# Kernel tuning notes

Measured on AMD Instinct MI355X. Metric: run time of the kernel, lower is better.

Reference implementation:

```python
"""Hybrid streaming-encoder trunk: DEPTH layers, each = [parallel gated token mixers (GLA || stick-breaking)] + [squared-ReLU MLP],
both sub-layers wrapped in sandwich RMSNorm and adaLN (shift/scale/gate) conditioning on a per-sequence vector c.

Inputs:  x (BATCH, SEQ, D_MODEL) float32, c (BATCH, D_MODEL) float32, stacked per-layer weights (leading dim DEPTH).
Output:  (BATCH, SEQ, D_MODEL).
"""
import jax, jax.numpy as jnp
from jax import lax
import numpy as np

D_MODEL = 2048
BATCH = 4
SEQ = 2048
DEPTH = 4

CHUNK = 64
Q_BLOCK = 128
GLA_HEADS = 4
GLA_DK = D_MODEL // 2 // GLA_HEADS
GLA_DV = D_MODEL // GLA_HEADS
GLA_K = GLA_HEADS * GLA_DK
GLA_V = GLA_HEADS * GLA_DV
GLA_GATE_RANK = 16
GLA_GATE_TAU = 16.0
SB_HEADS = 16
SB_DH = D_MODEL // SB_HEADS
SB_W = SB_HEADS * SB_DH
D_FF = 4 * D_MODEL
EPS = 1e-6
IN_SPLITS = (GLA_K, GLA_K, GLA_V, GLA_V, GLA_GATE_RANK, SB_W, SB_W, SB_W, D_MODEL, D_MODEL)
IN_COLS = GLA_K * 2 + GLA_V * 2 + GLA_GATE_RANK + SB_W * 3 + D_MODEL * 2


def rmsnorm(x, gain):
    xf = x.astype(jnp.float32)
    y = xf * lax.rsqrt(jnp.mean(xf * xf, axis=-1, keepdims=True) + EPS)
    return (y * gain.astype(jnp.float32)).astype(x.dtype)


def gla_branch(q, k, v, r, a_low, w_gate_up, b_gate, gn_gain):
    """Chunk-causal gated linear attention. q,k: (B,S,GLA_K); v,r: (B,S,GLA_V); a_low: (B,S,RANK).
    Every frame of chunk c reads the gated state after chunk c:
      S_c = diag(prod_{j in c} alpha_j) S_{c-1} + sum_{s in c} diag(prod_{j>s, j in c} alpha_j) k_s^T v_s,   o_t = q_t S_c."""
    B, S, _ = q.shape
    nc = S // CHUNK
    log_a = jax.nn.log_sigmoid((a_low @ w_gate_up + b_gate).astype(jnp.float32)) / GLA_GATE_TAU

    def heads(t, d):
        return t.astype(jnp.float32).reshape(B, nc, CHUNK, GLA_HEADS, d).transpose(1, 0, 3, 2, 4)

    qh = heads(q, GLA_DK) * (GLA_DK ** -0.5)
    kh = heads(k, GLA_DK)
    vh = heads(v, GLA_DV)
    gh = heads(log_a, GLA_DK)

    def step(state, inp):
        qc, kc, vc, gc = inp
        g = jnp.cumsum(gc, axis=2)
        g_tot = g[:, :, -1:, :]
        kv = jnp.einsum('bhck,bhcv->bhkv', kc * jnp.exp(g_tot - g), vc)
        state = jnp.exp(g_tot[:, :, 0, :, None]) * state + kv
        out = jnp.einsum('bhck,bhkv->bhcv', qc, state)
        return state, out

    s0 = jnp.zeros((B, GLA_HEADS, GLA_DK, GLA_DV), jnp.float32)
    _, o = lax.scan(step, s0, (qh, kh, vh, gh))
    o = o.transpose(1, 0, 3, 2, 4).reshape(B, S, GLA_HEADS, GLA_DV).astype(q.dtype)
    o = rmsnorm(o, gn_gain).reshape(B, S, GLA_V)
    return o * jax.nn.silu(r)


def sb_branch(q, k, v):
    """Stick-breaking attention, strictly causal, no positional encoding. q,k,v: (B,S,SB_W).
    A[t,s] = sigmoid(z_ts) * prod_{s<j<t} (1 - sigmoid(z_tj)), z = q.k/sqrt(d), computed in log space."""
    B, S, _ = q.shape

    def heads(t):
        return t.reshape(B, S, SB_HEADS, SB_DH).transpose(0, 2, 1, 3)

    qh, kh, vh = heads(q), heads(k), heads(v)
    scale = SB_DH ** -0.5
    outs = []
    for blk in range(S // Q_BLOCK):
        q0 = blk * Q_BLOCK
        end = q0 + Q_BLOCK
        qb = qh[:, :, q0:end]
        kb = kh[:, :, :end]
        vb = vh[:, :, :end]
        z = jnp.einsum('bhqd,bhkd->bhqk', qb, kb).astype(jnp.float32) * scale
        t_idx = q0 + jnp.arange(Q_BLOCK)[:, None]
        s_idx = jnp.arange(end)[None, :]
        past = s_idx < t_idx
        log_beta = jax.nn.log_sigmoid(z)
        log_1mb = jnp.where(past, jax.nn.log_sigmoid(-z), 0.0)
        after = lax.cumsum(log_1mb, axis=3, reverse=True) - log_1mb
        w = jnp.where(past, jnp.exp(log_beta + after), 0.0)
        outs.append(jnp.einsum('bhqk,bhkd->bhqd', w.astype(vb.dtype), vb))
    o = jnp.concatenate(outs, axis=2)
    return o.transpose(0, 2, 1, 3).reshape(B, S, SB_W)


def setup_inputs(seed: int = 0) -> dict:
    key = jax.random.key(seed)
    ks = jax.random.split(key, 16)
    L, D = DEPTH, D_MODEL

    def nrm(k, shape, fan_in):
        return jax.random.normal(k, shape, jnp.float32) * (fan_in ** -0.5)

    def gain(k, shape):
        return 1.0 + 0.05 * jax.random.normal(k, shape, jnp.float32)

    return {
        "x": jax.random.normal(ks[0], (BATCH, SEQ, D), jnp.float32),
        "c": jax.random.normal(ks[1], (BATCH, D), jnp.float32),
        "w_ada": nrm(ks[2], (L, D, 6 * D), D),
        "b_ada": 0.02 * jax.random.normal(ks[3], (L, 6 * D), jnp.float32),
        "norm_gains": gain(ks[4], (L, 4, D)),
        "w_in": nrm(ks[5], (L, D, IN_COLS), D),
        "w_gate_up": nrm(ks[6], (L, GLA_GATE_RANK, GLA_K), GLA_GATE_RANK),
        "b_gate": 0.1 * jax.random.normal(ks[7], (L, GLA_K), jnp.float32),
        "gla_norm_gain": gain(ks[8], (L, GLA_HEADS, GLA_DV)),
        "w_gla_o": nrm(ks[9], (L, GLA_V, D), GLA_V),
        "w_sb_o": nrm(ks[10], (L, SB_W, D), SB_W),
        "w_out": nrm(ks[11], (L, D, D), D),
        "w_ff1": nrm(ks[12], (L, D, D_FF), D),
        "w_ff2": nrm(ks[13], (L, D_FF, D), D_FF),
    }


def reference(x, c, w_ada, b_ada, norm_gains, w_in, w_gate_up, b_gate, gla_norm_gain,
              w_gla_o, w_sb_o, w_out, w_ff1, w_ff2):
    split_idx = [int(i) for i in np.cumsum(IN_SPLITS)[:-1]]
    c_act = jax.nn.silu(c)
    for l in range(DEPTH):
        mod = (c_act @ w_ada[l] + b_ada[l])[:, None, :]
        sh1, sc1, g1, sh2, sc2, g2 = jnp.split(mod, 6, axis=-1)
        ng = norm_gains[l]

        h = rmsnorm(x, ng[0]) * (1.0 + sc1) + sh1
        proj = h @ w_in[l]
        (q_a, k_a, v_a, r_a, a_low, q_b, k_b, v_b,
         gate_a, gate_b) = jnp.split(proj, split_idx, axis=-1)
        y_a = gla_branch(q_a, k_a, v_a, r_a, a_low, w_gate_up[l], b_gate[l], gla_norm_gain[l]) @ w_gla_o[l]
        y_b = sb_branch(q_b, k_b, v_b) @ w_sb_o[l]
        mixed = jax.nn.sigmoid(gate_a) * y_a + jax.nn.sigmoid(gate_b) * y_b
        x = x + g1 * rmsnorm(mixed @ w_out[l], ng[1])

        h = rmsnorm(x, ng[2]) * (1.0 + sc2) + sh2
        f = jnp.square(jax.nn.relu(h @ w_ff1[l])) @ w_ff2[l]
        x = x + g2 * rmsnorm(f, ng[3])
    return x
```

## Files before the change

### kernel.hip

```cpp
#include <hip/hip_runtime.h>
#include <cstdio>
#include <cstdint>

#ifndef N_LAUNCHES
#define N_LAUNCHES 1
#endif
#ifndef FAST_GEMM
#define FAST_GEMM 31
#endif
#ifndef FAST_GLA
#define FAST_GLA 1
#endif
#ifndef FAST_SB
#define FAST_SB 1
#endif

#define GAS __attribute__((address_space(1)))
#define LAS __attribute__((address_space(3)))
typedef unsigned short bf16;
typedef float f32x4 __attribute__((ext_vector_type(4)));
typedef float f32x2 __attribute__((ext_vector_type(2)));
typedef float f32x16 __attribute__((ext_vector_type(16)));
typedef short bf16x8 __attribute__((ext_vector_type(8)));
typedef unsigned v4u __attribute__((ext_vector_type(4)));
typedef unsigned v2u __attribute__((ext_vector_type(2)));
typedef GAS unsigned gu32;
#define RLX_AGENT __ATOMIC_RELAXED, __HIP_MEMORY_SCOPE_AGENT
#define LDS_WAIT() asm volatile("s_waitcnt lgkmcnt(0)" ::: "memory")
#define VM_WAIT() asm volatile("s_waitcnt vmcnt(0)" ::: "memory")

constexpr int DM = 2048, NB = 4, SEQ = 2048, DEPTH = 4, MTOK = NB * SEQ;
constexpr int GH = 4, GDK = 256, GDV = 512, GK = 1024, GV = 2048, RANK = 16, SH = 16, SDH = 128, DFF = 8192, INCOLS = 16400;
constexpr int C_QA = 0, C_KA = 1024, C_VA = 2048, C_RA = 4096, C_AL = 6144, C_QB = 6160, C_KB = 8208, C_VB = 10256, C_GA = 12304, C_GB = 14352;
constexpr float EPS = 1e-6f;
constexpr int NWAVES = 8, NTHR = 512;

constexpr size_t MiB = 1u << 20;
constexpr size_t WS_CTL = 0, CTL_ZERO_BYTES = 1 * MiB;
constexpr size_t WS_MOD = 1 * MiB;
constexpr size_t WS_WA = 2 * MiB;
constexpr size_t WS_DEC = 3 * MiB;
constexpr size_t WS_W = 4 * MiB;
constexpr size_t WL_IN = 0, WL_GO = 64 * MiB, WL_SO = 72 * MiB, WL_OUT = 80 * MiB, WL_FF1 = 88 * MiB, WL_FF2 = 120 * MiB, WL_STRIDE = 152 * MiB;
constexpr size_t WS_H = 612 * MiB;
constexpr size_t WS_PROJ = 644 * MiB;
constexpr size_t WS_QA = WS_PROJ, WS_RA = WS_QA + 16 * MiB, WS_QB = WS_RA + 32 * MiB, WS_KB = WS_QB + 32 * MiB, WS_GA = WS_KB + 32 * MiB, WS_GB = WS_GA + 32 * MiB,
                 WS_KAT = WS_GB + 32 * MiB, WS_VAT = WS_KAT + 16 * MiB, WS_VBT = WS_VAT + 32 * MiB;
constexpr size_t WS_F1 = WS_PROJ;
constexpr size_t WS_GT = 900 * MiB;
constexpr size_t WS_OG = 916 * MiB, WS_GIN = 948 * MiB, WS_SBO = 980 * MiB;
constexpr size_t WS_TMP = 1012 * MiB;
constexpr size_t WS_MIX = 1076 * MiB;
constexpr size_t WS_M2 = 1108 * MiB;
constexpr size_t WS_END = 1172 * MiB;
static_assert(WS_VBT + 32 * MiB == 900 * MiB, "proj map");

constexpr int CW_TMO = 0, CW_CODE = 1, CW_BAR = 4096;
constexpr int RING_BYTES = 131072, LDSCTL_OFF = RING_BYTES, MISC_OFF = LDSCTL_OFF + 320, LDS_BYTES = 147456;

__device__ __forceinline__ float bf2f(unsigned b) { return __uint_as_float(b << 16); }
__device__ __forceinline__ unsigned f2bf(float f) { unsigned u = __float_as_uint(f); return (u + 0x7fffu + ((u >> 16) & 1u)) >> 16; }
// ... 409 lines not shown
        }
        __syncthreads();
    }
}

__device__ __forceinline__ int win_src_col(int d) {
    if (d < 1024) return C_QA + d;
    if (d < 3072) return C_RA + d - 1024;
    if (d < 5120) return C_QB + d - 3072;
    if (d < 7168) return C_KB + d - 5120;
    if (d < 9216) return C_GA + d - 7168;
    if (d < 11264) return C_GB + d - 9216;
    if (d < 12288) return C_KA + d - 11264;
    if (d < 14336) return C_VA + d - 12288;
    return C_VB + d - 14336;
}
__device__ __forceinline__ void tr_item(const float* src, int lds_, bf16* dst, int ldd, LAS float* scr, int lane) {
#pragma unroll 8
    for (int i = 0; i < 32; ++i) { const int kk = 2 * i + (lane >> 5); scr[kk * 33 + (lane & 31)] = src[(size_t)kk * lds_ + (lane & 31)]; }
    LDS_WAIT(); asm volatile("" ::: "memory");
    const int c = lane & 7;
#pragma unroll
    for (int j = 0; j < 4; ++j) { const int n = (lane >> 3) + 8 * j; const LAS float* s = scr + (8 * c) * 33 + n;
        v4u o; o.x = pk2(s[0 * 33], s[1 * 33]); o.y = pk2(s[2 * 33], s[3 * 33]); o.z = pk2(s[4 * 33], s[5 * 33]); o.w = pk2(s[6 * 33], s[7 * 33]);
        *(v4u*)(dst + (size_t)n * ldd + 8 * c) = o; }
    LDS_WAIT(); asm volatile("" ::: "memory");
}
__device__ __forceinline__ void p0_transposes(Frame& F) {
    LAS float* scr = (LAS float*)(F.lds + F.wave * 16384);
    const int gw = F.bx * NWAVES + F.wave, ngw = F.G * NWAVES, lane = F.lane;
    constexpr int I_IN = 32 * 512, I_SQ = 32 * 64, I_F1 = 32 * 256, I_F2 = 128 * 64, I_L = I_IN + 3 * I_SQ + I_F1 + I_F2;
    for (int it = gw; it < DEPTH * I_L; it += ngw) {
        const int l = it / I_L; int r = it % I_L; unsigned char* wl = F.ws + WS_W + (size_t)l * WL_STRIDE;
        if (r < I_IN) { const int kb = r / 512, d0 = (r % 512) * 32;
            tr_item(F.w_in + (size_t)l * DM * INCOLS + (size_t)(kb * 64) * INCOLS + win_src_col(d0), INCOLS, (bf16*)(wl + WL_IN) + (size_t)d0 * DM + kb * 64, DM, scr, lane); continue; }
        r -= I_IN;
        if (r < I_SQ) { const int kb = r / 64, n0 = (r % 64) * 32;
            tr_item(F.w_go + (size_t)l * DM * DM + (size_t)(kb * 64) * DM + n0, DM, (bf16*)(wl + WL_GO) + (size_t)n0 * DM + kb * 64, DM, scr, lane); continue; }
        r -= I_SQ;
        if (r < I_SQ) { const int kb = r / 64, n0 = (r % 64) * 32;
            tr_item(F.w_so + (size_t)l * DM * DM + (size_t)(kb * 64) * DM + n0, DM, (bf16*)(wl + WL_SO) + (size_t)n0 * DM + kb * 64, DM, scr, lane); continue; }
        r -= I_SQ;
        if (r < I_SQ) { const int kb = r / 64, n0 = (r % 64) * 32;
            tr_item(F.w_out + (size_t)l * DM * DM + (size_t)(kb * 64) * DM + n0, DM, (bf16*)(wl + WL_OUT) + (size_t)n0 * DM + kb * 64, DM, scr, lane); continue; }
        r -= I_SQ;
        if (r < I_F1) { const int kb = r / 256, n0 = (r % 256) * 32;
            tr_item(F.w_ff1 + (size_t)l * DM * DFF + (size_t)(kb * 64) * DFF + n0, DFF, (bf16*)(wl + WL_FF1) + (size_t)n0 * DM + kb * 64, DM, scr, lane); continue; }
        r -= I_F1;
        { const int kb = r / 64, n0 = (r % 64) * 32;
            tr_item(F.w_ff2 + (size_t)l * DFF * DM + (size_t)(kb * 64) * DM + n0, DM, (bf16*)(wl + WL_FF2) + (size_t)n0 * DFF + kb * 64, DFF, scr, lane); }
    }
}

__device__ __forceinline__ void row_load(const float* p, int lane, f32x4 (&v)[8]) {
#pragma unroll
    for (int j = 0; j < 8; ++j) v[j] = *(const f32x4*)(p + 256 * j + 4 * lane);
}
__device__ __forceinline__ float row_rstd(const f32x4 (&v)[8]) {
    float s = 0.f;
#pragma unroll
    for (int j = 0; j < 8; ++j) s += (v[j].x * v[j].x + v[j].y * v[j].y) + (v[j].z * v[j].z + v[j].w * v[j].w);
    return rsqrtf(wave_sum(s) * (1.f / DM) + EPS);
}
__device__ __forceinline__ void row_emit_h(const f32x4 (&x)[8], const float* ng, const float* sc, const float* sh, bf16* hrow, int lane) {
    const float rs = row_rstd(x);
#pragma unroll
    for (int j = 0; j < 8; ++j) {
        const int o = 256 * j + 4 * lane;
        const f32x4 g = *(const f32x4*)(ng + o), s = *(const f32x4*)(sc + o), t = *(const f32x4*)(sh + o);
        const f32x4 hv = x[j] * rs * g * (1.f + s) + t;
        v2u w; w.x = pk2(hv.x, hv.y); w.y = pk2(hv.z, hv.w);
        *(v2u*)(hrow + o) = w;
    }
}
template <int MODE> __device__ __forceinline__ void row_phase(Frame& F, int l) {
    const int gw = F.bx * NWAVES + F.wave, ngw = F.G * NWAVES, lane = F.lane;
    const float* MOD = WSP(float, WS_MOD); bf16* H = WSP(bf16, WS_H); const float* M2 = WSP(float, WS_M2);
    for (int m = gw; m < MTOK; m += ngw) {
        const int b = m / SEQ; const float* modp = MOD + (size_t)(l * NB + b) * (6 * DM);
        f32x4 x[8];
        if (MODE == 0) {
            row_load(F.x + (size_t)m * DM, lane, x);
            row_emit_h(x, F.ng + (size_t)(l * 4 + 0) * DM, modp + DM, modp, H + (size_t)m * DM, lane);
        } else {
            const float* xs = ((MODE == 1 && l == 0) ? F.x : F.out) + (size_t)m * DM;
            row_load(xs, lane, x);
            f32x4 y[8]; row_load(M2 + (size_t)m * DM, lane, y);
            const float rs = row_rstd(y);
            const float* g = modp + (MODE == 1 ? 2 * DM : 5 * DM); const float* ngy = F.ng + (size_t)(l * 4 + (MODE == 1 ? 1 : 3)) * DM;
#pragma unroll
            for (int j = 0; j < 8; ++j) { const int o = 256 * j + 4 * lane; const f32x4 gv = *(const f32x4*)(g + o), nv = *(const f32x4*)(ngy + o);
                x[j] = x[j] + gv * (y[j] * rs * nv); *(f32x4*)(F.out + (size_t)m * DM + o) = x[j]; }
            if (MODE == 1) row_emit_h(x, F.ng + (size_t)(l * 4 + 2) * DM, modp + 4 * DM, modp + 3 * DM, H + (size_t)m * DM, lane);
            else if (l + 1 < DEPTH) { const float* modn = MOD + (size_t)((l + 1) * NB + b) * (6 * DM);
                row_emit_h(x, F.ng + (size_t)((l + 1) * 4 + 0) * DM, modn + DM, modn, H + (size_t)m * DM, lane); }
        }
    }
}

__device__ __forceinline__ void gcalc(Frame& F, int l) {
    LAS float* al = (LAS float*)F.lds;
    const bf16* H = WSP(bf16, WS_H); bf16* GT = WSP(bf16, WS_GT); float* DEC = WSP(float, WS_DEC);
    for (int u = F.bx; u < 256; u += F.G) {
        const int cc = u >> 1, kd = (u & 1) * 512 + F.tid;
        {
            const int t = F.tid >> 3, r0 = (F.tid & 7) * 2; float a0 = 0.f, a1 = 0.f;
            const bf16* hp = H + (size_t)(cc * 64 + t) * DM; const float* wp = F.w_in + (size_t)l * DM * INCOLS + C_AL + r0;
            for (int k0 = 0; k0 < DM; k0 += 8) {
                const v4u hv = *(const v4u*)(hp + k0);
                const float hh[8] = {bf2f(hv.x & 0xffffu), bf2f(hv.x >> 16), bf2f(hv.y & 0xffffu), bf2f(hv.y >> 16), bf2f(hv.z & 0xffffu), bf2f(hv.z >> 16), bf2f(hv.w & 0xffffu), bf2f(hv.w >> 16)};
#pragma unroll
                for (int i = 0; i < 8; ++i) { const f32x2 w = *(const f32x2*)(wp + (size_t)(k0 + i) * INCOLS); a0 += hh[i] * bf2f(f2bf(w.x)); a1 += hh[i] * bf2f(f2bf(w.y)); }
            }
            al[t * 16 + r0] = a0; al[t * 16 + r0 + 1] = a1;
        }
        __syncthreads();
        float wg[16];
#pragma unroll
        for (int r = 0; r < 16; ++r) wg[r] = F.w_gu[(size_t)(l * RANK + r) * GK + kd];
        const float bg = F.b_gate[(size_t)l * GK + kd];
        float la[64];
#pragma unroll
        for (int t = 0; t < 64; ++t) { float s = bg;
#pragma unroll
            for (int r = 0; r < 16; ++r) s += al[t * 16 + r] * wg[r];
            la[t] = logsig(s) * 0.0625f; }
        float suf = 0.f;
#pragma unroll
        for (int t8 = 7; t8 >= 0; --t8) { float g[8];
#pragma unroll
            for (int i = 7; i >= 0; --i) { g[i] = __expf(suf); suf += la[t8 * 8 + i]; }
            v4u w; w.x = pk2(g[0], g[1]); w.y = pk2(g[2], g[3]); w.z = pk2(g[4], g[5]); w.w = pk2(g[6], g[7]);
            *(v4u*)(GT + (size_t)kd * MTOK + cc * 64 + t8 * 8) = w; }
        DEC[(size_t)cc * GK + kd] = __expf(suf);
        __syncthreads();
    }
}

__device__ __forceinline__ void gla_gold(Frame& F) {
    LAS float* S = (LAS float*)F.lds;
    LAS float* vv = (LAS float*)(F.lds + 33792);
    LAS bf16* kp = (LAS bf16*)(F.lds + 33792 + 8320);
    LAS bf16* qq = (LAS bf16*)(F.lds + 33792 + 8320 + 33792);
    const bf16* KAT = WSP(bf16, WS_KAT); const bf16* GT = WSP(bf16, WS_GT); const bf16* VAT = WSP(bf16, WS_VAT); const bf16* QA = WSP(bf16, WS_QA);
    const float* DEC = WSP(float, WS_DEC); bf16* OG = WSP(bf16, WS_OG);
    for (int u = F.bx; u < 256; u += F.G) {
        const int b = u >> 6, hg = (u >> 4) & 3, vs = u & 15;
        for (int i = F.tid; i < 256 * 33; i += NTHR) S[i] = 0.f;
        __syncthreads();
        for (int c = 0; c < 32; ++c) {
            const int T0 = b * SEQ + c * 64, cc = b * 32 + c;
            { const int k = F.tid >> 1, t0 = (F.tid & 1) * 32; const size_t go = (size_t)(hg * GDK + k) * MTOK + T0 + t0;
#pragma unroll
              for (int i = 0; i < 32; ++i) kp[k * 66 + t0 + i] = (bf16)f2bf(bf2f(KAT[go + i]) * bf2f(GT[go + i])); }
            { const int v = F.tid >> 4, t0 = (F.tid & 15) * 4; const size_t go = (size_t)(hg * GDV + vs * 32 + v) * MTOK + T0 + t0;
#pragma unroll
              for (int i = 0; i < 4; ++i) vv[v * 65 + t0 + i] = bf2f(VAT[go + i]); }
            { const int t = F.tid >> 3, k0 = (F.tid & 7) * 32; const size_t go = (size_t)(T0 + t) * GK + hg * GDK + k0;
#pragma unroll
              for (int i = 0; i < 32; ++i) qq[t * 258 + k0 + i] = QA[go + i]; }
            __syncthreads();
#pragma unroll 1
            for (int i = 0; i < 16; ++i) { const int e = F.tid + 512 * i, k = e >> 5, v = e & 31;
                float acc = S[k * 33 + v] * DEC[(size_t)cc * GK + hg * GDK + k];
                for (int t = 0; t < 64; ++t) acc += bf2f(kp[k * 66 + t]) * vv[v * 65 + t];
                S[k * 33 + v] = acc; }
            __syncthreads();
#pragma unroll 1
            for (int i = 0; i < 4; ++i) { const int e = F.tid + 512 * i, t = e >> 5, v = e & 31; float acc = 0.f;
                for (int k = 0; k < 256; ++k) acc += bf2f(qq[t * 258 + k]) * S[k * 33 + v];
                OG[(size_t)(T0 + t) * GV + hg * GDV + vs * 32 + v] = (bf16)f2bf(acc); }
            __syncthreads();
        }
    }
}

__device__ __forceinline__ void sb_gold(Frame& F) {
    const int gw = F.bx * NWAVES + F.wave, ngw = F.G * NWAVES, lane = F.lane;
    const bf16* QB = WSP(bf16, WS_QB); const bf16* KB = WSP(bf16, WS_KB); const bf16* VBT = WSP(bf16, WS_VBT); bf16* SBO = WSP(bf16, WS_SBO);
    for (int rid = gw; rid < NB * SH * SEQ; rid += ngw) {
        const int t = rid % SEQ, bh = rid / SEQ, b = bh / SH, h = bh % SH;
        const unsigned qw = *(const unsigned*)(QB + (size_t)(b * SEQ + t) * DM + h * SDH + 2 * lane);
        const float q0 = bf2f(qw & 0xffffu), q1 = bf2f(qw >> 16);
        float o0 = 0.f, o1 = 0.f, P = 1.f;
        const bf16* v0p = VBT + (size_t)(h * SDH + 2 * lane) * MTOK + b * SEQ; const bf16* v1p = v0p + MTOK;
        for (int s = t - 1; s >= 0; --s) {
            if (P == 0.f) break;
            const unsigned kw = *(const unsigned*)(KB + (size_t)(b * SEQ + s) * DM + h * SDH + 2 * lane);
            float z = wave_sum(q0 * bf2f(kw & 0xffffu) + q1 * bf2f(kw >> 16));
            z = fminf(fmaxf(z, -80.f), 80.f);
            const float e = __expf(-z), beta = __builtin_amdgcn_rcpf(1.f + e), w = beta * P;
            P *= e * beta;
            o0 += w * bf2f(v0p[s]); o1 += w * bf2f(v1p[s]);
        }
        *(unsigned*)(SBO + (size_t)(b * SEQ + t) * DM + h * SDH + 2 * lane) = pk2(o0, o1);
    }
}

typedef __bf16 bf16x2v __attribute__((ext_vector_type(2)));
__device__ __forceinline__ unsigned cvtpk(float lo, float hi) { f32x2 v = {lo, hi}; bf16x2v b = __builtin_convertvector(v, bf16x2v); return __builtin_bit_cast(unsigned, b); }
__device__ __forceinline__ float blo(unsigned w) { return __uint_as_float(w << 16); }
__device__ __forceinline__ float bhi(unsigned w) { return __uint_as_float(w & 0xffff0000u); }
__device__ __forceinline__ void gla_fast(Frame& F) {
    LAS float* Pl = (LAS float*)F.lds;
    const bf16* KAT = WSP(bf16, WS_KAT); const bf16* GT = WSP(bf16, WS_GT); const bf16* VAT = WSP(bf16, WS_VAT); const bf16* QA = WSP(bf16, WS_QA);
    const float* DEC = WSP(float, WS_DEC); bf16* OG = WSP(bf16, WS_OG);
    const int lane = F.lane, w = F.wave, r31 = lane & 31, hh = lane >> 5, tid = F.tid;
    for (int u = F.bx; u < 256; u += F.G) {
        const int b = u >> 6, hg = (u >> 4) & 3, vs = u & 15;
        f32x16 S;
#pragma unroll
        for (int e = 0; e < 16; ++e) S[e] = 0.f;
        const bf16* kp_ = KAT + (size_t)(hg * GDK + 32 * w + r31) * MTOK + b * SEQ + 8 * hh;
        const bf16* gp_ = GT + (size_t)(hg * GDK + 32 * w + r31) * MTOK + b * SEQ + 8 * hh;
        const bf16* vp_ = VAT + (size_t)(hg * GDV + vs * 32 + r31) * MTOK + b * SEQ + 8 * hh;
        const float* dp_ = DEC + (size_t)(b * 32) * GK + hg * GDK + 32 * w + 4 * hh;
        const bf16* qp_ = QA + (size_t)(b * SEQ + r31) * GK + hg * GDK + 32 * w + 4 * hh;
        for (int c = 0; c < 32; ++c) {
            const int T0 = c * 64;
            v4u kA[4], gA[4], vB[4]; f32x4 dc[4]; v2u qA[2][2][2];
#pragma unroll
            for (int s_ = 0; s_ < 4; ++s_) { kA[s_] = *(const v4u*)(kp_ + T0 + 16 * s_); gA[s_] = *(const v4u*)(gp_ + T0 + 16 * s_); vB[s_] = *(const v4u*)(vp_ + T0 + 16 * s_); dc[s_] = *(const f32x4*)(dp_ + (size_t)c * GK + 8 * s_); }
#pragma unroll
            for (int tb = 0; tb < 2; ++tb)
#pragma unroll
                for (int s2 = 0; s2 < 2; ++s2) { const bf16* q = qp_ + (size_t)(T0 + tb * 32) * GK + 16 * s2; qA[tb][s2][0] = *(const v2u*)q; qA[tb][s2][1] = *(const v2u*)(q + 8); }
#pragma unroll
            for (int e = 0; e < 16; ++e) S[e] *= dc[e >> 2][e & 3];
#pragma unroll
            for (int s_ = 0; s_ < 4; ++s_) {
                v4u kpk;
                kpk.x = cvtpk(blo(kA[s_].x) * blo(gA[s_].x), bhi(kA[s_].x) * bhi(gA[s_].x)); kpk.y = cvtpk(blo(kA[s_].y) * blo(gA[s_].y), bhi(kA[s_].y) * bhi(gA[s_].y));
                kpk.z = cvtpk(blo(kA[s_].z) * blo(gA[s_].z), bhi(kA[s_].z) * bhi(gA[s_].z)); kpk.w = cvtpk(blo(kA[s_].w) * blo(gA[s_].w), bhi(kA[s_].w) * bhi(gA[s_].w));
                S = __builtin_amdgcn_mfma_f32_32x32x16_bf16(__builtin_bit_cast(bf16x8, kpk), __builtin_bit_cast(bf16x8, vB[s_]), S, 0, 0, 0);
            }
            v4u sf[2];
#pragma unroll
            for (int s2 = 0; s2 < 2; ++s2) { sf[s2].x = cvtpk(S[8 * s2 + 0], S[8 * s2 + 1]); sf[s2].y = cvtpk(S[8 * s2 + 2], S[8 * s2 + 3]); sf[s2].z = cvtpk(S[8 * s2 + 4], S[8 * s2 + 5]); sf[s2].w = cvtpk(S[8 * s2 + 6], S[8 * s2 + 7]); }
            LAS float* pl = Pl + (size_t)(c & 1) * 16384 + w * 2048;
#pragma unroll
            for (int tb = 0; tb < 2; ++tb) {
                f32x16 po;
#pragma unroll
                for (int e = 0; e < 16; ++e) po[e] = 0.f;
#pragma unroll
                for (int s2 = 0; s2 < 2; ++s2) { v4u a; a.x = qA[tb][s2][0].x; a.y = qA[tb][s2][0].y; a.z = qA[tb][s2][1].x; a.w = qA[tb][s2][1].y;
                    po = __builtin_amdgcn_mfma_f32_32x32x16_bf16(__builtin_bit_cast(bf16x8, a), __builtin_bit_cast(bf16x8, sf[s2]), po, 0, 0, 0); }
#pragma unroll
                for (int e = 0; e < 16; ++e) pl[(tb * 32 + (e & 3) + 8 * (e >> 2) + 4 * hh) * 32 + r31] = po[e];
            }
            __syncthreads();
            {   const int tok = tid >> 3, v4 = (tid & 7) * 4; const LAS float* rp = Pl + (size_t)(c & 1) * 16384 + tok * 32 + v4;
                f32x4 acc = *(const LAS f32x4*)rp;
#pragma unroll
                for (int ww = 1; ww < 8; ++ww) acc += *(const LAS f32x4*)(rp + ww * 2048);
                v2u o2; o2.x = cvtpk(acc.x, acc.y); o2.y = cvtpk(acc.z, acc.w);
                *(v2u*)(OG + (size_t)(b * SEQ + T0 + tok) * GV + hg * GDV + vs * 32 + v4) = o2; }
        }
        __syncthreads();
    }
}

__device__ __forceinline__ void sb_fast(Frame& F) {
    LAS unsigned char* Kt = F.lds;
    LAS unsigned char* Vt = F.lds + 2 * 17408;
    volatile LAS unsigned* flg = (volatile LAS unsigned*)(F.lds + 4 * 17408);
    const bf16* QB = WSP(bf16, WS_QB); const bf16* KB = WSP(bf16, WS_KB); const bf16* VBT = WSP(bf16, WS_VBT); bf16* SBO = WSP(bf16, WS_SBO);
    const int lane = F.lane, wave = F.wave, r31 = lane & 31, hh = lane >> 5, tid = F.tid;
    for (int u = F.bx; u < 512; u += F.G) {
        const int bh = u >> 3, qb = u & 7, b = bh >> 4, h = bh & 15;
        const int t = qb * 256 + 32 * wave + r31, twmax = qb * 256 + 32 * wave + 31;
        v4u qf[8];
        { const bf16* qp = QB + (size_t)(b * SEQ + t) * DM + h * SDH + 8 * hh;
#pragma unroll
          for (int s_ = 0; s_ < 8; ++s_) qf[s_] = *(const v4u*)(qp + 16 * s_); }
        f32x16 o[4];
#pragma unroll
        for (int d = 0; d < 4; ++d)
#pragma unroll
            for (int e = 0; e < 16; ++e) o[d][e] = 0.f;
        float P = 1.f;
        const int kt_hi = qb * 4 + 3;
        const int c0 = tid, c1 = tid + 512;
        const bf16* kg0 = KB + (size_t)(b * SEQ + (c0 >> 4)) * DM + h * SDH + (c0 & 15) * 8; const bf16* kg1 = KB + (size_t)(b * SEQ + (c1 >> 4)) * DM + h * SDH + (c1 & 15) * 8;
        const bf16* vg0 = VBT + (size_t)(h * SDH + (c0 >> 3)) * MTOK + b * SEQ + (c0 & 7) * 8; const bf16* vg1 = VBT + (size_t)(h * SDH + (c1 >> 3)) * MTOK + b * SEQ + (c1 & 7) * 8;
        const int kl0 = (c0 >> 4) * 272 + (c0 & 15) * 16, kl1 = (c1 >> 4) * 272 + (c1 & 15) * 16, vl0 = (c0 >> 3) * 136 + (c0 & 7) * 16, vl1 = (c1 >> 3) * 136 + (c1 & 7) * 16;
        v4u rk0, rk1, rv0, rv1;
        rk0 = *(const v4u*)(kg0 + (size_t)kt_hi * 64 * DM); rk1 = *(const v4u*)(kg1 + (size_t)kt_hi * 64 * DM); rv0 = *(const v4u*)(vg0 + kt_hi * 64); rv1 = *(const v4u*)(vg1 + kt_hi * 64);
        *(LAS v4u*)(Kt + kl0) = rk0; *(LAS v4u*)(Kt + kl1) = rk1;
        *(LAS v2u*)(Vt + vl0) = (v2u){rv0.x, rv0.y}; *(LAS v2u*)(Vt + vl0 + 8) = (v2u){rv0.z, rv0.w}; *(LAS v2u*)(Vt + vl1) = (v2u){rv1.x, rv1.y}; *(LAS v2u*)(Vt + vl1 + 8) = (v2u){rv1.z, rv1.w};
        __syncthreads();
        int it = 0;
        for (int kt = kt_hi; kt >= 0; --kt, ++it) {
            const int buf = it & 1;
            if (kt > 0) { rk0 = *(const v4u*)(kg0 + (size_t)(kt - 1) * 64 * DM); rk1 = *(const v4u*)(kg1 + (size_t)(kt - 1) * 64 * DM); rv0 = *(const v4u*)(vg0 + (kt - 1) * 64); rv1 = *(const v4u*)(vg1 + (kt - 1) * 64); }
            const bool alive = __builtin_amdgcn_ballot_w64(P != 0.f) != 0ull;
            if (alive && kt * 64 < twmax) {
                const LAS unsigned char* kb_ = Kt + buf * 17408 + r31 * 272 + 16 * hh;
                f32x16 sa[2];
#pragma unroll
                for (int kb = 0; kb < 2; ++kb) {
#pragma unroll
                    for (int e = 0; e < 16; ++e) sa[kb][e] = 0.f;
#pragma unroll
                    for (int s_ = 0; s_ < 8; ++s_) { const v4u a = *(const LAS v4u*)(kb_ + kb * 32 * 272 + 32 * s_);
                        sa[kb] = __builtin_amdgcn_mfma_f32_32x32x16_bf16(__builtin_bit_cast(bf16x8, a), __builtin_bit_cast(bf16x8, qf[s_]), sa[kb], 0, 0, 0); }
                }
                float run = P; v4u pf[2][2];
#pragma unroll
                for (int kb = 1; kb >= 0; --kb) {
// ... 37 lines not shown
#pragma unroll
          for (int d = 0; d < 4; ++d)
#pragma unroll
              for (int g = 0; g < 4; ++g) { v2u w2; w2.x = cvtpk(o[d][4 * g], o[d][4 * g + 1]); w2.y = cvtpk(o[d][4 * g + 2], o[d][4 * g + 3]); *(v2u*)(op + d * 32 + 8 * g) = w2; } }
        __syncthreads();
    }
}

__device__ __forceinline__ void gla_gate(Frame& F, int l) {
    const int gw = F.bx * NWAVES + F.wave, ngw = F.G * NWAVES, lane = F.lane;
    const bf16* OG = WSP(bf16, WS_OG); const bf16* RA = WSP(bf16, WS_RA); bf16* GIN = WSP(bf16, WS_GIN);
    for (int m = gw; m < MTOK; m += ngw) {
#pragma unroll
        for (int hg = 0; hg < 4; ++hg) {
            const size_t o = (size_t)m * GV + hg * GDV + 8 * lane;
            const v4u ov = *(const v4u*)(OG + o), rv = *(const v4u*)(RA + o);
            float x[8]; x[0] = bf2f(ov.x & 0xffffu); x[1] = bf2f(ov.x >> 16); x[2] = bf2f(ov.y & 0xffffu); x[3] = bf2f(ov.y >> 16);
            x[4] = bf2f(ov.z & 0xffffu); x[5] = bf2f(ov.z >> 16); x[6] = bf2f(ov.w & 0xffffu); x[7] = bf2f(ov.w >> 16);
            float r[8]; r[0] = bf2f(rv.x & 0xffffu); r[1] = bf2f(rv.x >> 16); r[2] = bf2f(rv.y & 0xffffu); r[3] = bf2f(rv.y >> 16);
            r[4] = bf2f(rv.z & 0xffffu); r[5] = bf2f(rv.z >> 16); r[6] = bf2f(rv.w & 0xffffu); r[7] = bf2f(rv.w >> 16);
            float s = 0.f;
#pragma unroll
            for (int i = 0; i < 8; ++i) s += x[i] * x[i];
            const float rs = rsqrtf(wave_sum(s) * (1.f / GDV) + EPS);
            const float* gp = F.gn + (size_t)(l * GH + hg) * GDV + 8 * lane;
            const f32x4 g0 = *(const f32x4*)gp, g1 = *(const f32x4*)(gp + 4);
            const float gg[8] = {g0.x, g0.y, g0.z, g0.w, g1.x, g1.y, g1.z, g1.w};
            float y[8];
#pragma unroll
            for (int i = 0; i < 8; ++i) y[i] = x[i] * rs * gg[i] * r[i];
            v4u w; w.x = pk2(y[0], y[1]); w.y = pk2(y[2], y[3]); w.z = pk2(y[4], y[5]); w.w = pk2(y[6], y[7]);
            *(v4u*)(GIN + o) = w;
        }
    }
}

constexpr int NPHASE = 2 + 9 * DEPTH;
struct Args { const float* in[14]; float* out; unsigned char* ws; int ph_lo, ph_hi, use_bar, pad; };
__global__ void __launch_bounds__(NTHR, 2) fwd(Args args) {
    extern __shared__ __attribute__((aligned(16))) unsigned char lds[];
    Frame F;
    F.lds = (LAS unsigned char*)lds; F.tid = threadIdx.x; F.lane = F.tid & 63; F.wave = __builtin_amdgcn_readfirstlane(F.tid >> 6); F.G = gridDim.x; F.bx = blockIdx.x;
    F.x = args.in[0]; F.c = args.in[1]; F.w_ada = args.in[2]; F.b_ada = args.in[3]; F.ng = args.in[4]; F.w_in = args.in[5]; F.w_gu = args.in[6]; F.b_gate = args.in[7];
    F.gn = args.in[8]; F.w_go = args.in[9]; F.w_so = args.in[10]; F.w_out = args.in[11]; F.w_ff1 = args.in[12]; F.w_ff2 = args.in[13]; F.out = args.out; F.ws = args.ws;
    volatile LAS unsigned* MISC = (volatile LAS unsigned*)(F.lds + MISC_OFF);
    for (int u = F.tid; u < (LDS_BYTES - LDSCTL_OFF) / 4; u += NTHR) ((LAS unsigned*)(F.lds + LDSCTL_OFF))[u] = 0u;
    __syncthreads();
    XcdBarrier bar; bar.bar = (unsigned*)(F.ws + WS_CTL) + CW_BAR; bar.x = 0; bar.st = nullptr;
    if (args.use_bar) bar = xcd_barrier_post((unsigned*)(F.ws + WS_CTL) + CW_BAR, MISC + 8);
    const int lo = args.ph_lo, hi = args.ph_hi;
#define IN(k) (lo <= (k) && (k) < hi)
#define SEAM(k) do { if (IN(k) && IN((k) + 1)) xcd_barrier(bar); } while (0)

    if (IN(0)) { p0_mod(F); if (FAST_GEMM) p0_transposes(F); } SEAM(0);
    if (IN(1)) { row_phase<0>(F, 0); } SEAM(1);
    for (int l = 0; l < DEPTH; ++l) {
        const int pb = 2 + 9 * l;
        { int t_ = threadIdx.x; asm volatile("" : "+v"(t_)); F.tid = t_; F.lane = t_ & 63; }
        if (IN(pb + 0)) {
            gcalc(F, l);
            if (FAST_GEMM & 1) {
                __syncthreads();
                pg8::Gemm g{WSP(bf16, WS_H), (const bf16*)(F.ws + WS_W + (size_t)l * WL_STRIDE + WL_IN), MTOK, 16384, DM}; pg8::ProjOrder S; S.init(MTOK, 16384, F.G, F.bx);
                pg8::EpiProj E{WSP(bf16, WS_QA), WSP(bf16, WS_RA), WSP(bf16, WS_QB), WSP(bf16, WS_KB), WSP(bf16, WS_GA), WSP(bf16, WS_GB), WSP(bf16, WS_KAT), WSP(bf16, WS_VAT), WSP(bf16, WS_VBT)};
                pg8::gemm_phase<pg8::EpiProj, pg8::ProjOrder, true, true>(F.lds, g, S, E);
            } else {
            GEpiProj E{WSP(bf16, WS_QA), WSP(bf16, WS_RA), WSP(bf16, WS_QB), WSP(bf16, WS_KB), WSP(bf16, WS_GA), WSP(bf16, WS_GB), WSP(bf16, WS_KAT), WSP(bf16, WS_VAT), WSP(bf16, WS_VBT)};
            gold_gemm(F, WSP(bf16, WS_H), DM, F.w_in + (size_t)l * DM * INCOLS, INCOLS, MTOK, INCOLS, DM, E);
            }
        } SEAM(pb + 0);
        if (IN(pb + 1)) {
            if (FAST_GLA) gla_fast(F); else gla_gold(F);
            __syncthreads();
            if (FAST_SB) sb_fast(F); else sb_gold(F);
        } SEAM(pb + 1);
        if (IN(pb + 2)) { gla_gate(F, l); } SEAM(pb + 2);
        if (IN(pb + 3)) {
            if (FAST_GEMM & 2) {
                const unsigned char* wl = F.ws + WS_W + (size_t)l * WL_STRIDE;
                { pg8::Gemm g{WSP(bf16, WS_GIN), (const bf16*)(wl + WL_GO), MTOK, DM, GV}; pg8::StaticOrder S; S.init(MTOK, DM, F.G, F.bx);
                  pg8::EpiGateA E{WSP(float, WS_TMP), WSP(bf16, WS_GA), DM}; pg8::gemm_phase<pg8::EpiGateA, pg8::StaticOrder, false, true>(F.lds, g, S, E); }
                { pg8::Gemm g{WSP(bf16, WS_SBO), (const bf16*)(wl + WL_SO), MTOK, DM, DM}; pg8::StaticOrder S; S.init(MTOK, DM, F.G, F.bx);
                  pg8::EpiGateB E{WSP(float, WS_TMP), WSP(bf16, WS_GB), WSP(bf16, WS_MIX), DM}; pg8::gemm_phase<pg8::EpiGateB, pg8::StaticOrder, false, true>(F.lds, g, S, E); }
            } else {
            GEpiGateA EA{WSP(float, WS_TMP), WSP(bf16, WS_GA)};
            gold_gemm(F, WSP(bf16, WS_GIN), GV, F.w_go + (size_t)l * GV * DM, DM, MTOK, DM, GV, EA);
            GEpiGateB EB{WSP(float, WS_TMP), WSP(bf16, WS_GB), WSP(bf16, WS_MIX)};
            gold_gemm(F, WSP(bf16, WS_SBO), DM, F.w_so + (size_t)l * DM * DM, DM, MTOK, DM, DM, EB);
            }
        } SEAM(pb + 3);
        if (IN(pb + 4)) {
            if (FAST_GEMM & 4) {
                pg8::Gemm g{WSP(bf16, WS_MIX), (const bf16*)(F.ws + WS_W + (size_t)l * WL_STRIDE + WL_OUT), MTOK, DM, DM}; pg8::StaticOrder S; S.init(MTOK, DM, F.G, F.bx);
                pg8::EpiF32 E{WSP(float, WS_M2), DM}; pg8::gemm_phase<pg8::EpiF32, pg8::StaticOrder, false, true>(F.lds, g, S, E);
            } else {
            GEpiF32 E{WSP(float, WS_M2), DM};
            gold_gemm(F, WSP(bf16, WS_MIX), DM, F.w_out + (size_t)l * DM * DM, DM, MTOK, DM, DM, E);
            }
        } SEAM(pb + 4);
        if (IN(pb + 5)) { row_phase<1>(F, l); } SEAM(pb + 5);
        if (IN(pb + 6)) {
            if (FAST_GEMM & 8) {
                pg8::Gemm g{WSP(bf16, WS_H), (const bf16*)(F.ws + WS_W + (size_t)l * WL_STRIDE + WL_FF1), MTOK, DFF, DM}; pg8::StaticOrder S; S.init(MTOK, DFF, F.G, F.bx);
                pg8::EpiRelu2 E{WSP(bf16, WS_F1), DFF}; pg8::gemm_phase<pg8::EpiRelu2, pg8::StaticOrder, true, true>(F.lds, g, S, E);
            } else {
            GEpiRelu2 E{WSP(bf16, WS_F1), DFF};
            gold_gemm(F, WSP(bf16, WS_H), DM, F.w_ff1 + (size_t)l * DM * DFF, DFF, MTOK, DFF, DM, E);
            }
        } SEAM(pb + 6);
        if (IN(pb + 7)) {
            if (FAST_GEMM & 16) {
                pg8::Gemm g{WSP(bf16, WS_F1), (const bf16*)(F.ws + WS_W + (size_t)l * WL_STRIDE + WL_FF2), MTOK, DM, DFF}; pg8::StaticOrder S; S.init(MTOK, DM, F.G, F.bx);
                pg8::EpiF32 E{WSP(float, WS_M2), DM}; pg8::gemm_phase<pg8::EpiF32, pg8::StaticOrder, false, true>(F.lds, g, S, E);
            } else {
            GEpiF32 E{WSP(float, WS_M2), DM};
            gold_gemm(F, WSP(bf16, WS_F1), DFF, F.w_ff2 + (size_t)l * DFF * DM, DM, MTOK, DM, DFF, E);
            }
        } SEAM(pb + 7);
        if (IN(pb + 8)) { row_phase<2>(F, l); } SEAM(pb + 8);
    }
#undef IN
#undef SEAM
}

extern "C" void kernel_launch(void* const* d_in, const int* in_sizes, int n_in, void* d_out, int out_size, void* d_ws, size_t ws_size, hipStream_t stream) {
    static int grid = 0;
    if (grid == 0) {
        if (n_in != 14 || out_size != MTOK * DM || ws_size < WS_END) { fprintf(stderr, "kernel_launch: unexpected shapes (n_in %d out %d ws %zu)\n", n_in, out_size, ws_size); grid = -1; return; }
        int dev = 0, cus = 0, per_cu = 0;
        if (hipGetDevice(&dev) != hipSuccess || hipDeviceGetAttribute(&cus, hipDeviceAttributeMultiprocessorCount, dev) != hipSuccess) { grid = -1; return; }
        if (hipFuncSetAttribute((const void*)fwd, hipFuncAttributeMaxDynamicSharedMemorySize, LDS_BYTES) != hipSuccess) { fprintf(stderr, "kernel_launch: hipFuncSetAttribute failed\n"); grid = -1; return; }
        if (hipOccupancyMaxActiveBlocksPerMultiprocessor(&per_cu, (const void*)fwd, NTHR, LDS_BYTES) != hipSuccess || per_cu < 1) fprintf(stderr, "kernel_launch: occupancy query says %d\n", per_cu);
        (void)hipGetLastError();
        grid = cus;
    }
    if (grid < 0) return;
    (void)hipMemsetAsync((char*)d_ws + WS_CTL, 0, CTL_ZERO_BYTES, stream);
    Args a{};
    for (int i = 0; i < 14; ++i) a.in[i] = (const float*)d_in[i];
    a.out = (float*)d_out; a.ws = (unsigned char*)d_ws;
#if N_LAUNCHES == 1
    a.ph_lo = 0; a.ph_hi = NPHASE; a.use_bar = 1;
    hipLaunchKernelGGL(fwd, dim3(grid), dim3(NTHR), LDS_BYTES, stream, a);
#else
    for (int p = 0; p < NPHASE; ++p) { a.ph_lo = p; a.ph_hi = p + 1; a.use_bar = 0; hipLaunchKernelGGL(fwd, dim3(grid), dim3(NTHR), LDS_BYTES, stream, a); }
#endif
}
```

Measured before the change: 7.282 ms.

## Use MFMA for gate low-rank projection and double-buffer GLA chunk loads

```diff
diff --git a/kernel.hip b/kernel.hip
--- a/kernel.hip
+++ b/kernel.hip
@@ -5,8 +5,14 @@
 #ifndef N_LAUNCHES
 #define N_LAUNCHES 1
 #endif
+#ifndef DUP
+#define DUP 0
+#endif
 #ifndef FAST_GEMM
 #define FAST_GEMM 31
+#endif
+#ifndef FAST_GCALC
+#define FAST_GCALC 1
 #endif
 #ifndef FAST_GLA
 #define FAST_GLA 1
@@ -522,6 +528,12 @@
     }
 }
 
+__device__ __forceinline__ void p0_wa(Frame& F) {
+    bf16* WA = WSP(bf16, WS_WA);
+    for (int i = F.bx * NTHR + F.tid; i < DEPTH * RANK * DM; i += F.G * NTHR) { const int l = i / (RANK * DM), r = (i / DM) % RANK, k = i % DM;
+        WA[i] = (bf16)f2bf(F.w_in[(size_t)l * DM * INCOLS + (size_t)k * INCOLS + C_AL + r]); }
+}
+
 __device__ __forceinline__ void row_load(const float* p, int lane, f32x4 (&v)[8]) {
 #pragma unroll
     for (int j = 0; j < 8; ++j) v[j] = *(const f32x4*)(p + 256 * j + 4 * lane);
@@ -573,6 +585,20 @@
     const bf16* H = WSP(bf16, WS_H); bf16* GT = WSP(bf16, WS_GT); float* DEC = WSP(float, WS_DEC);
     for (int u = F.bx; u < 256; u += F.G) {
         const int cc = u >> 1, kd = (u & 1) * 512 + F.tid;
+        if (FAST_GCALC) {
+            LAS float* part = (LAS float*)(F.lds + 8192);
+            const int tb = F.wave & 3, kh = F.wave >> 2, lane = F.lane;
+            const bf16* ap = H + (size_t)(cc * 64 + tb * 16 + (lane & 15)) * DM + kh * 1024 + 8 * (lane >> 4);
+            const bf16* bp = WSP(bf16, WS_WA) + (size_t)(l * RANK + (lane & 15)) * DM + kh * 1024 + 8 * (lane >> 4);
+            f32x4 acc = {0.f, 0.f, 0.f, 0.f};
+#pragma unroll 8
+            for (int i = 0; i < 32; ++i) { const v4u a = *(const v4u*)(ap + 32 * i), bb = *(const v4u*)(bp + 32 * i);
+                acc = __builtin_amdgcn_mfma_f32_16x16x32_bf16(__builtin_bit_cast(bf16x8, a), __builtin_bit_cast(bf16x8, bb), acc, 0, 0, 0); }
+#pragma unroll
+            for (int e = 0; e < 4; ++e) part[(kh * 64 + tb * 16 + (lane >> 4) * 4 + e) * 16 + (lane & 15)] = acc[e];
+            __syncthreads();
+            for (int i = F.tid; i < 1024; i += NTHR) al[i] = part[i] + part[1024 + i];
+        } else
         {
             const int t = F.tid >> 3, r0 = (F.tid & 7) * 2; float a0 = 0.f, a1 = 0.f;
             const bf16* hp = H + (size_t)(cc * 64 + t) * DM; const float* wp = F.w_in + (size_t)l * DM * INCOLS + C_AL + r0;
@@ -671,6 +697,54 @@
 __device__ __forceinline__ unsigned cvtpk(float lo, float hi) { f32x2 v = {lo, hi}; bf16x2v b = __builtin_convertvector(v, bf16x2v); return __builtin_bit_cast(unsigned, b); }
 __device__ __forceinline__ float blo(unsigned w) { return __uint_as_float(w << 16); }
 __device__ __forceinline__ float bhi(unsigned w) { return __uint_as_float(w & 0xffff0000u); }
+struct GlaRegs { v4u kA[4], gA[4], vB[4]; f32x4 dc[4]; v2u qA[2][2][2]; };
+__device__ __forceinline__ void gla_load(GlaRegs& R, int c, const bf16* kp_, const bf16* gp_, const bf16* vp_, const float* dp_, const bf16* qp_) {
+    const int T0 = c * 64;
+#pragma unroll
+    for (int s_ = 0; s_ < 4; ++s_) { R.kA[s_] = *(const v4u*)(kp_ + T0 + 16 * s_); R.gA[s_] = *(const v4u*)(gp_ + T0 + 16 * s_); R.vB[s_] = *(const v4u*)(vp_ + T0 + 16 * s_); R.dc[s_] = *(const f32x4*)(dp_ + (size_t)c * GK + 8 * s_); }
+#pragma unroll
+    for (int tb = 0; tb < 2; ++tb)
+#pragma unroll
+        for (int s2 = 0; s2 < 2; ++s2) { const bf16* q = qp_ + (size_t)(T0 + tb * 32) * GK + 16 * s2; R.qA[tb][s2][0] = *(const v2u*)q; R.qA[tb][s2][1] = *(const v2u*)(q + 8); }
+}
+__device__ __forceinline__ void gla_pin(GlaRegs& R) {
+    asm volatile("" : "+v"(R.kA[0]), "+v"(R.kA[1]), "+v"(R.kA[2]), "+v"(R.kA[3]), "+v"(R.gA[0]), "+v"(R.gA[1]), "+v"(R.gA[2]), "+v"(R.gA[3]),
+                      "+v"(R.vB[0]), "+v"(R.vB[1]), "+v"(R.vB[2]), "+v"(R.vB[3]), "+v"(R.dc[0]), "+v"(R.dc[1]), "+v"(R.dc[2]), "+v"(R.dc[3]));
+    asm volatile("" : "+v"(R.qA[0][0][0]), "+v"(R.qA[0][0][1]), "+v"(R.qA[0][1][0]), "+v"(R.qA[0][1][1]), "+v"(R.qA[1][0][0]), "+v"(R.qA[1][0][1]), "+v"(R.qA[1][1][0]), "+v"(R.qA[1][1][1]));
+}
+__device__ __forceinline__ void gla_step(const GlaRegs& R, f32x16& S, int c, LAS float* Pl, bf16* og, int w, int r31, int hh, int tid) {
+#pragma unroll
+    for (int e = 0; e < 16; ++e) S[e] *= R.dc[e >> 2][e & 3];
+#pragma unroll
+    for (int s_ = 0; s_ < 4; ++s_) {
+        v4u kpk;
+        kpk.x = cvtpk(blo(R.kA[s_].x) * blo(R.gA[s_].x), bhi(R.kA[s_].x) * bhi(R.gA[s_].x)); kpk.y = cvtpk(blo(R.kA[s_].y) * blo(R.gA[s_].y), bhi(R.kA[s_].y) * bhi(R.gA[s_].y));
+        kpk.z = cvtpk(blo(R.kA[s_].z) * blo(R.gA[s_].z), bhi(R.kA[s_].z) * bhi(R.gA[s_].z)); kpk.w = cvtpk(blo(R.kA[s_].w) * blo(R.gA[s_].w), bhi(R.kA[s_].w) * bhi(R.gA[s_].w));
+        S = __builtin_amdgcn_mfma_f32_32x32x16_bf16(__builtin_bit_cast(bf16x8, kpk), __builtin_bit_cast(bf16x8, R.vB[s_]), S, 0, 0, 0);
+    }
+    v4u sf[2];
+#pragma unroll
+    for (int s2 = 0; s2 < 2; ++s2) { sf[s2].x = cvtpk(S[8 * s2 + 0], S[8 * s2 + 1]); sf[s2].y = cvtpk(S[8 * s2 + 2], S[8 * s2 + 3]); sf[s2].z = cvtpk(S[8 * s2 + 4], S[8 * s2 + 5]); sf[s2].w = cvtpk(S[8 * s2 + 6], S[8 * s2 + 7]); }
+    LAS float* pl = Pl + (size_t)(c & 1) * 16384 + w * 2048;
+#pragma unroll
+    for (int tb = 0; tb < 2; ++tb) {
+        f32x16 po;
+#pragma unroll
+        for (int e = 0; e < 16; ++e) po[e] = 0.f;
+#pragma unroll
+        for (int s2 = 0; s2 < 2; ++s2) { v4u a; a.x = R.qA[tb][s2][0].x; a.y = R.qA[tb][s2][0].y; a.z = R.qA[tb][s2][1].x; a.w = R.qA[tb][s2][1].y;
+            po = __builtin_amdgcn_mfma_f32_32x32x16_bf16(__builtin_bit_cast(bf16x8, a), __builtin_bit_cast(bf16x8, sf[s2]), po, 0, 0, 0); }
+#pragma unroll
+        for (int e = 0; e < 16; ++e) pl[(tb * 32 + (e & 3) + 8 * (e >> 2) + 4 * hh) * 32 + r31] = po[e];
+    }
+    asm volatile("s_waitcnt lgkmcnt(0)" ::: "memory"); __builtin_amdgcn_s_barrier(); asm volatile("" ::: "memory");
+    {   const int tok = tid >> 3, v4 = (tid & 7) * 4; const LAS float* rp = Pl + (size_t)(c & 1) * 16384 + tok * 32 + v4;
+        f32x4 acc = *(const LAS f32x4*)rp;
+#pragma unroll
+        for (int ww = 1; ww < 8; ++ww) acc += *(const LAS f32x4*)(rp + ww * 2048);
+        v2u o2; o2.x = cvtpk(acc.x, acc.y); o2.y = cvtpk(acc.z, acc.w);
+        *(v2u*)(og + (size_t)(c * 64 + tok) * GV + v4) = o2; }
+}
 __device__ __forceinline__ void gla_fast(Frame& F) {
     LAS float* Pl = (LAS float*)F.lds;
     const bf16* KAT = WSP(bf16, WS_KAT); const bf16* GT = WSP(bf16, WS_GT); const bf16* VAT = WSP(bf16, WS_VAT); const bf16* QA = WSP(bf16, WS_QA);
@@ -686,46 +760,17 @@
         const bf16* vp_ = VAT + (size_t)(hg * GDV + vs * 32 + r31) * MTOK + b * SEQ + 8 * hh;
         const float* dp_ = DEC + (size_t)(b * 32) * GK + hg * GDK + 32 * w + 4 * hh;
         const bf16* qp_ = QA + (size_t)(b * SEQ + r31) * GK + hg * GDK + 32 * w + 4 * hh;
-        for (int c = 0; c < 32; ++c) {
-            const int T0 = c * 64;
-            v4u kA[4], gA[4], vB[4]; f32x4 dc[4]; v2u qA[2][2][2];
-#pragma unroll
-            for (int s_ = 0; s_ < 4; ++s_) { kA[s_] = *(const v4u*)(kp_ + T0 + 16 * s_); gA[s_] = *(const v4u*)(gp_ + T0 + 16 * s_); vB[s_] = *(const v4u*)(vp_ + T0 + 16 * s_); dc[s_] = *(const f32x4*)(dp_ + (size_t)c * GK + 8 * s_); }
-#pragma unroll
-            for (int tb = 0; tb < 2; ++tb)
-#pragma unroll
-                for (int s2 = 0; s2 < 2; ++s2) { const bf16* q = qp_ + (size_t)(T0 + tb * 32) * GK + 16 * s2; qA[tb][s2][0] = *(const v2u*)q; qA[tb][s2][1] = *(const v2u*)(q + 8); }
-#pragma unroll
-            for (int e = 0; e < 16; ++e) S[e] *= dc[e >> 2][e & 3];
-#pragma unroll
-            for (int s_ = 0; s_ < 4; ++s_) {
-                v4u kpk;
-                kpk.x = cvtpk(blo(kA[s_].x) * blo(gA[s_].x), bhi(kA[s_].x) * bhi(gA[s_].x)); kpk.y = cvtpk(blo(kA[s_].y) * blo(gA[s_].y), bhi(kA[s_].y) * bhi(gA[s_].y));
-                kpk.z = cvtpk(blo(kA[s_].z) * blo(gA[s_].z), bhi(kA[s_].z) * bhi(gA[s_].z)); kpk.w = cvtpk(blo(kA[s_].w) * blo(gA[s_].w), bhi(kA[s_].w) * bhi(gA[s_].w));
-                S = __builtin_amdgcn_mfma_f32_32x32x16_bf16(__builtin_bit_cast(bf16x8, kpk), __builtin_bit_cast(bf16x8, vB[s_]), S, 0, 0, 0);
-            }
-            v4u sf[2];
-#pragma unroll
-            for (int s2 = 0; s2 < 2; ++s2) { sf[s2].x = cvtpk(S[8 * s2 + 0], S[8 * s2 + 1]); sf[s2].y = cvtpk(S[8 * s2 + 2], S[8 * s2 + 3]); sf[s2].z = cvtpk(S[8 * s2 + 4], S[8 * s2 + 5]); sf[s2].w = cvtpk(S[8 * s2 + 6], S[8 * s2 + 7]); }
-            LAS float* pl = Pl + (size_t)(c & 1) * 16384 + w * 2048;
-#pragma unroll
-            for (int tb = 0; tb < 2; ++tb) {
-                f32x16 po;
-#pragma unroll
-                for (int e = 0; e < 16; ++e) po[e] = 0.f;
-#pragma unroll
-                for (int s2 = 0; s2 < 2; ++s2) { v4u a; a.x = qA[tb][s2][0].x; a.y = qA[tb][s2][0].y; a.z = qA[tb][s2][1].x; a.w = qA[tb][s2][1].y;
-                    po = __builtin_amdgcn_mfma_f32_32x32x16_bf16(__builtin_bit_cast(bf16x8, a), __builtin_bit_cast(bf16x8, sf[s2]), po, 0, 0, 0); }
-#pragma unroll
-                for (int e = 0; e < 16; ++e) pl[(tb * 32 + (e & 3) + 8 * (e >> 2) + 4 * hh) * 32 + r31] = po[e];
-            }
-            __syncthreads();
-            {   const int tok = tid >> 3, v4 = (tid & 7) * 4; const LAS float* rp = Pl + (size_t)(c & 1) * 16384 + tok * 32 + v4;
-                f32x4 acc = *(const LAS f32x4*)rp;
-#pragma unroll
-                for (int ww = 1; ww < 8; ++ww) acc += *(const LAS f32x4*)(rp + ww * 2048);
-                v2u o2; o2.x = cvtpk(acc.x, acc.y); o2.y = cvtpk(acc.z, acc.w);
-                *(v2u*)(OG + (size_t)(b * SEQ + T0 + tok) * GV + hg * GDV + vs * 32 + v4) = o2; }
+        bf16* og = OG + (size_t)(b * SEQ) * GV + hg * GDV + vs * 32;
+        GlaRegs R0, R1;
+        gla_load(R0, 0, kp_, gp_, vp_, dp_, qp_);
+        for (int c = 0; c < 32; c += 2) {
+            gla_pin(R0); __builtin_amdgcn_sched_barrier(0);
+            gla_load(R1, c + 1, kp_, gp_, vp_, dp_, qp_); __builtin_amdgcn_sched_barrier(0);
+            gla_step(R0, S, c, Pl, og, w, r31, hh, tid);
+            gla_pin(R1); __builtin_amdgcn_sched_barrier(0);
+            if (c + 2 < 32) gla_load(R0, c + 2, kp_, gp_, vp_, dp_, qp_);
+            __builtin_amdgcn_sched_barrier(0);
+            gla_step(R1, S, c + 1, Pl, og, w, r31, hh, tid);
         }
         __syncthreads();
     }
@@ -869,13 +914,14 @@
 #define IN(k) (lo <= (k) && (k) < hi)
 #define SEAM(k) do { if (IN(k) && IN((k) + 1)) xcd_barrier(bar); } while (0)
 
-    if (IN(0)) { p0_mod(F); if (FAST_GEMM) p0_transposes(F); } SEAM(0);
+    if (IN(0)) { for (int rep = 0; rep < ((DUP & 1) ? 2 : 1); ++rep) { p0_mod(F); if (FAST_GEMM) p0_transposes(F); p0_wa(F); __syncthreads(); } } SEAM(0);
     if (IN(1)) { row_phase<0>(F, 0); } SEAM(1);
     for (int l = 0; l < DEPTH; ++l) {
         const int pb = 2 + 9 * l;
         { int t_ = threadIdx.x; asm volatile("" : "+v"(t_)); F.tid = t_; F.lane = t_ & 63; }
         if (IN(pb + 0)) {
-            gcalc(F, l);
+            for (int rep = 0; rep < ((DUP & 2) ? 2 : 1); ++rep) gcalc(F, l);
+            for (int rep = 0; rep < ((DUP & 4) ? 2 : 1); ++rep)
             if (FAST_GEMM & 1) {
                 __syncthreads();
                 pg8::Gemm g{WSP(bf16, WS_H), (const bf16*)(F.ws + WS_W + (size_t)l * WL_STRIDE + WL_IN), MTOK, 16384, DM}; pg8::ProjOrder S; S.init(MTOK, 16384, F.G, F.bx);
@@ -887,12 +933,12 @@
             }
         } SEAM(pb + 0);
         if (IN(pb + 1)) {
-            if (FAST_GLA) gla_fast(F); else gla_gold(F);
-            __syncthreads();
-            if (FAST_SB) sb_fast(F); else sb_gold(F);
+            for (int rep = 0; rep < ((DUP & 8) ? 2 : 1); ++rep) { if (FAST_GLA) gla_fast(F); else gla_gold(F); __syncthreads(); }
+            for (int rep = 0; rep < ((DUP & 256) ? 2 : 1); ++rep) { if (FAST_SB) sb_fast(F); else sb_gold(F); __syncthreads(); }
         } SEAM(pb + 1);
-        if (IN(pb + 2)) { gla_gate(F, l); } SEAM(pb + 2);
+        if (IN(pb + 2)) { for (int rep = 0; rep < ((DUP & 16) ? 2 : 1); ++rep) gla_gate(F, l); } SEAM(pb + 2);
         if (IN(pb + 3)) {
+            for (int rep = 0; rep < ((DUP & 32) ? 2 : 1); ++rep)
             if (FAST_GEMM & 2) {
                 const unsigned char* wl = F.ws + WS_W + (size_t)l * WL_STRIDE;
                 { pg8::Gemm g{WSP(bf16, WS_GIN), (const bf16*)(wl + WL_GO), MTOK, DM, GV}; pg8::StaticOrder S; S.init(MTOK, DM, F.G, F.bx);
@@ -907,6 +953,7 @@
             }
         } SEAM(pb + 3);
         if (IN(pb + 4)) {
+            for (int rep = 0; rep < ((DUP & 32) ? 2 : 1); ++rep)
             if (FAST_GEMM & 4) {
                 pg8::Gemm g{WSP(bf16, WS_MIX), (const bf16*)(F.ws + WS_W + (size_t)l * WL_STRIDE + WL_OUT), MTOK, DM, DM}; pg8::StaticOrder S; S.init(MTOK, DM, F.G, F.bx);
                 pg8::EpiF32 E{WSP(float, WS_M2), DM}; pg8::gemm_phase<pg8::EpiF32, pg8::StaticOrder, false, true>(F.lds, g, S, E);
@@ -917,6 +964,7 @@
         } SEAM(pb + 4);
         if (IN(pb + 5)) { row_phase<1>(F, l); } SEAM(pb + 5);
         if (IN(pb + 6)) {
+            for (int rep = 0; rep < ((DUP & 64) ? 2 : 1); ++rep)
             if (FAST_GEMM & 8) {
                 pg8::Gemm g{WSP(bf16, WS_H), (const bf16*)(F.ws + WS_W + (size_t)l * WL_STRIDE + WL_FF1), MTOK, DFF, DM}; pg8::StaticOrder S; S.init(MTOK, DFF, F.G, F.bx);
                 pg8::EpiRelu2 E{WSP(bf16, WS_F1), DFF}; pg8::gemm_phase<pg8::EpiRelu2, pg8::StaticOrder, true, true>(F.lds, g, S, E);
@@ -926,6 +974,7 @@
             }
         } SEAM(pb + 6);
         if (IN(pb + 7)) {
+            for (int rep = 0; rep < ((DUP & 64) ? 2 : 1); ++rep)
             if (FAST_GEMM & 16) {
                 pg8::Gemm g{WSP(bf16, WS_F1), (const bf16*)(F.ws + WS_W + (size_t)l * WL_STRIDE + WL_FF2), MTOK, DM, DFF}; pg8::StaticOrder S; S.init(MTOK, DM, F.G, F.bx);
                 pg8::EpiF32 E{WSP(float, WS_M2), DM}; pg8::gemm_phase<pg8::EpiF32, pg8::StaticOrder, false, true>(F.lds, g, S, E);
```

Result: faster. 6.686 ms (-8.2%).
